# Kernel tuning notes

Hardware: AMD Instinct MI355X
Metric: run time of the kernel (lower is better)

Reference implementation:

```python
import math
import jax
import jax.numpy as jnp
from jax import lax
import numpy as np


D_MODEL = 1024
BATCH = 2
SEQ = 16384
DEPTH = 2
DEC_BATCH = 16
DEC_SEQ = 2048

PLE_DIM = 256
D_FF = 2816
ROPE_THETA = 10000.0
NORM_EPS = 1e-6
Q_BLOCK = 128
N_BRANCH = 4
BRANCH_WIDTH = 256
NEG_BIG = -1e30

MLA_HEADS = 4
MLA_Q_RANK = 256
MLA_KV_RANK = 128
MLA_NOPE = 64
MLA_ROPE = 32
MLA_V = 64

DIFF_HEADS = 4
DIFF_HD = 32
DIFF_VD = 2 * DIFF_HD
DIFF_QK = 2 * DIFF_HEADS * DIFF_HD
DIFF_V_COLS = DIFF_HEADS * DIFF_VD

DN_HEADS = 4
DN_DK = 64
DN_DV = 64
DN_CONV = 5
DN_CHUNK = 64
DN_QKV = DN_HEADS * (2 * DN_DK + DN_DV)

DIL_GROUPS = ((128, 1), (512, 4), (2048, 16))
DIL_HEADS = 4
DIL_HD = 64
DIL_COLS = len(DIL_GROUPS) * DIL_HEADS * DIL_HD

IN_SIZES = (MLA_Q_RANK, MLA_KV_RANK, MLA_ROPE,
            DIFF_QK, DIFF_QK, DIFF_V_COLS,
            DN_QKV, DN_HEADS, DN_HEADS, DN_HEADS, DN_HEADS, DN_HEADS * DN_DV,
            DIL_COLS, DIL_COLS, DIL_COLS)
IN_COLS = sum(IN_SIZES)


def rmsnorm(x, g):
    xf = x.astype(jnp.float32)
    y = xf * lax.rsqrt(jnp.mean(xf * xf, axis=-1, keepdims=True) + NORM_EPS)
    return (y * g.astype(jnp.float32)).astype(x.dtype)


def l2norm(x):
    return x * lax.rsqrt(jnp.sum(x * x, axis=-1, keepdims=True) + NORM_EPS)


def swiglu(x, w1, w3, w2):
    return (jax.nn.silu(x @ w1) * (x @ w3)) @ w2


def rope(x):
    S, d = x.shape[1], x.shape[-1]
    inv = ROPE_THETA ** (-jnp.arange(0, d, 2, dtype=jnp.float32) / d)
    ang = jnp.arange(S, dtype=jnp.float32)[:, None] * inv[None, :]
    cos = jnp.cos(ang)[None, :, None, :]
    sin = jnp.sin(ang)[None, :, None, :]
    xf = x.astype(jnp.float32)
    x1, x2 = xf[..., : d // 2], xf[..., d // 2:]
    return jnp.concatenate([x1 * cos - x2 * sin, x2 * cos + x1 * sin], axis=-1).astype(x.dtype)


def split_cols(t, sizes):
    offs = np.cumsum(sizes)[:-1].tolist()
    return jnp.split(t, offs, axis=-1)


def softmax_attention(q, k, v, scale):
    B, S, H, dk = q.shape
    nb = S // Q_BLOCK
    qb = jnp.moveaxis(q.reshape(B, nb, Q_BLOCK, H, dk), 1, 0)

    def block(qi):
        s = jnp.einsum('bqhd,bkhd->bhqk', qi, k, preferred_element_type=jnp.float32) * scale
        p = jax.nn.softmax(s, axis=-1).astype(v.dtype)
        return jnp.einsum('bhqk,bkhe->bqhe', p, v)

    o = lax.map(block, qb)
    return jnp.moveaxis(o, 0, 1).reshape(B, S, H, v.shape[-1])


def mla_mixer(c_q, c_kv, k_r, q_norm, kv_norm, w_uq, w_ukv):
    B, S, _ = c_q.shape
    q = (rmsnorm(c_q, q_norm) @ w_uq).reshape(B, S, MLA_HEADS, MLA_NOPE + MLA_ROPE)
    q = jnp.concatenate([q[..., :MLA_NOPE], rope(q[..., MLA_NOPE:])], axis=-1)
    kv = (rmsnorm(c_kv, kv_norm) @ w_ukv).reshape(B, S, MLA_HEADS, MLA_NOPE + MLA_V)
    k_nope, v = kv[..., :MLA_NOPE], kv[..., MLA_NOPE:]
    k_rope = rope(k_r[:, :, None, :])
    k = jnp.concatenate([k_nope, jnp.broadcast_to(k_rope, (B, S, MLA_HEADS, MLA_ROPE))], axis=-1)
    o = softmax_attention(q, k, v, (MLA_NOPE + MLA_ROPE) ** -0.5)
    return o.reshape(B, S, MLA_HEADS * MLA_V)


def diff_mixer(q, k, v, lam, subln, lambda_init):
    B, S, _ = q.shape
    H, d = DIFF_HEADS, DIFF_HD
    q = rope(q.reshape(B, S, 2 * H, d)).reshape(B, S, H, 2, d)
    k = rope(k.reshape(B, S, 2 * H, d)).reshape(B, S, H, 2, d)
    v = v.reshape(B, S, H, DIFF_VD)
    lf = lam.astype(jnp.float32)
    lambda_full = jnp.exp(jnp.sum(lf[0] * lf[1])) - jnp.exp(jnp.sum(lf[2] * lf[3])) + lambda_init
    nb = S // Q_BLOCK
    qb = jnp.moveaxis(q.reshape(B, nb, Q_BLOCK, H, 2, d), 1, 0)

    def block(qi):
        s = jnp.einsum('bqhmd,bkhmd->bhmqk', qi, k, preferred_element_type=jnp.float32) * d ** -0.5
        p = jax.nn.softmax(s, axis=-1)
        a = (p[:, :, 0] - lambda_full * p[:, :, 1]).astype(v.dtype)
        return jnp.einsum('bhqk,bkhe->bqhe', a, v)

    o = jnp.moveaxis(lax.map(block, qb), 0, 1).reshape(B, S, H, DIFF_VD)
    o = rmsnorm(o, subln) * (1.0 - lambda_init)
    return o.reshape(B, S, H * DIFF_VD)


def short_conv(x, w):
    K, C = w.shape
    pad = (K - 1) // 2
    return lax.conv_general_dilated(x, w[:, None, :].astype(x.dtype), window_strides=(1,),
                                    padding=[(pad, pad)], dimension_numbers=('NWC', 'WIO', 'NWC'),
                                    feature_group_count=C)


def gated_delta_chunked(q, k, v, beta, g):
    B, S, H, dk = q.shape
    dv = v.shape[-1]
    C = DN_CHUNK
    N = S // C

    def chunks(t):
        return jnp.swapaxes(t.reshape((B, N, C) + t.shape[2:]), 2, 3)

    qc, kc, vc, bc = chunks(q), chunks(k), chunks(v), chunks(beta)
    gc = jnp.cumsum(chunks(g), axis=-1)
    idx = jnp.arange(C)
    incl = idx[:, None] >= idx[None, :]
    strict = idx[:, None] > idx[None, :]
    decay = jnp.exp(jnp.where(incl, gc[..., :, None] - gc[..., None, :], -jnp.inf))
    kb = kc * bc[..., None]
    a_mat = jnp.where(strict, jnp.einsum('bnhid,bnhjd->bnhij', kb, kc) * decay, 0.0)
    t_mat = a_mat + jnp.eye(C, dtype=a_mat.dtype)
    rhs = jnp.concatenate([vc * bc[..., None], kb * jnp.exp(gc)[..., None]], axis=-1)
    sol = lax.linalg.triangular_solve(t_mat, rhs, left_side=True, lower=True, unit_diagonal=True)
    u, w = sol[..., :dv], sol[..., dv:]
    intra = jnp.einsum('bnhid,bnhjd->bnhij', qc, kc) * decay
    q_dec = qc * jnp.exp(gc)[..., None]
    k_dec = kc * jnp.exp(gc[..., -1:] - gc)[..., None]
    g_last = jnp.exp(gc[..., -1])

    def step(state, xs):
        u_i, w_i, q_i, k_i, a_i, gl = xs
        v_new = u_i - jnp.einsum('bhcd,bhde->bhce', w_i, state)
        o_i = jnp.einsum('bhcd,bhde->bhce', q_i, state) + jnp.einsum('bhij,bhje->bhie', a_i, v_new)
        state = state * gl[..., None, None] + jnp.einsum('bhcd,bhce->bhde', k_i, v_new)
        return state, o_i

    xs = tuple(jnp.moveaxis(t, 1, 0) for t in (u, w, q_dec, k_dec, intra, g_last))
    state0 = jnp.zeros((B, H, dk, dv), jnp.float32)
    _, o = lax.scan(step, state0, xs)
    return jnp.transpose(o, (1, 0, 3, 2, 4)).reshape(B, S, H, dv)


def deltanet_mixer(qkv, a_f, b_f, a_b, b_b, z, conv_w, a_log, dt_bias, out_norm):
    B, S, _ = qkv.shape
    H = DN_HEADS
    act = jax.nn.silu(short_conv(qkv, conv_w))
    q, k, v = jnp.split(act, [H * DN_DK, 2 * H * DN_DK], axis=-1)
    q = l2norm(q.reshape(B, S, H, DN_DK).astype(jnp.float32)) * DN_DK ** -0.5
    k = l2norm(k.reshape(B, S, H, DN_DK).astype(jnp.float32))
    v = v.reshape(B, S, H, DN_DV).astype(jnp.float32)
    al = a_log.astype(jnp.float32)
    dtb = dt_bias.astype(jnp.float32)
    beta_f = jax.nn.sigmoid(b_f.astype(jnp.float32))
    g_f = -jnp.exp(al[0]) * jax.nn.softplus(a_f.astype(jnp.float32) + dtb[0])
    beta_b = jax.nn.sigmoid(b_b.astype(jnp.float32))
    g_b = -jnp.exp(al[1]) * jax.nn.softplus(a_b.astype(jnp.float32) + dtb[1])
    flip = lambda t: jnp.flip(t, axis=1)
    o_f = gated_delta_chunked(q, k, v, beta_f, g_f)
    o_b = flip(gated_delta_chunked(flip(q), flip(k), flip(v), flip(beta_b), flip(g_b)))
    o = rmsnorm(o_f + o_b, out_norm) * jax.nn.silu(z.reshape(B, S, H, DN_DV).astype(jnp.float32))
    return o.reshape(B, S, H * DN_DV).astype(qkv.dtype)


def dilated_window_attention(q, k, v, dilation, radius):
    B, S, H, d = q.shape
    L = S // dilation
    blk = radius
    nb = -(-L // blk)
    Lp = nb * blk
    Bp = B * dilation

    def by_residue(t):
        return jnp.transpose(t.reshape(B, L, dilation, H, d), (0, 2, 1, 3, 4)).reshape(Bp, L, H, d)

    qr = jnp.pad(by_residue(q), ((0, 0), (0, Lp - L), (0, 0), (0, 0))).reshape(Bp, nb, blk, H, d)

    def windows(t):
        tb = jnp.pad(by_residue(t), ((0, 0), (blk, Lp - L + blk), (0, 0), (0, 0))).reshape(Bp, nb + 2, blk, H, d)
        return jnp.concatenate([tb[:, :-2], tb[:, 1:-1], tb[:, 2:]], axis=2)

    kw, vw = windows(k), windows(v)
    s = jnp.einsum('bnqhd,bnkhd->bnhqk', qr, kw, preferred_element_type=jnp.float32) * d ** -0.5
    bi = jnp.arange(nb)[:, None, None] * blk
    t_idx = bi + jnp.arange(blk)[None, :, None]
    u_idx = bi - blk + jnp.arange(3 * blk)[None, None, :]
    valid = (jnp.abs(u_idx - t_idx) <= radius) & (u_idx >= 0) & (u_idx < L)
    s = jnp.where(valid[None, :, None], s, NEG_BIG)
    m = jnp.max(s, axis=-1, keepdims=True)
    e = jnp.exp(s - m)
    den = jnp.sum(e, axis=-1, keepdims=True)
    o = jnp.einsum('bnhqk,bnkhd->bnqhd', (e / den).astype(vw.dtype), vw)
    lse = (m + jnp.log(den))[..., 0]
    o = o.reshape(Bp, Lp, H, d)[:, :L]
    o = jnp.transpose(o.reshape(B, dilation, L, H, d), (0, 2, 1, 3, 4)).reshape(B, S, H, d)
    lse = jnp.transpose(lse, (0, 1, 3, 2)).reshape(Bp, Lp, H)[:, :L]
    lse = jnp.transpose(lse.reshape(B, dilation, L, H), (0, 2, 1, 3)).reshape(B, S, H)
    return o, lse


def dilated_mixer(q, k, v):
    B, S, _ = q.shape
    G = len(DIL_GROUPS)
    q = rope(q.reshape(B, S, G * DIL_HEADS, DIL_HD)).reshape(B, S, G, DIL_HEADS, DIL_HD)
    k = rope(k.reshape(B, S, G * DIL_HEADS, DIL_HD)).reshape(B, S, G, DIL_HEADS, DIL_HD)
    v = v.reshape(B, S, G, DIL_HEADS, DIL_HD)
    outs, lses = [], []
    for gi, (window, dilation) in enumerate(DIL_GROUPS):
        o_g, lse_g = dilated_window_attention(q[:, :, gi], k[:, :, gi], v[:, :, gi], dilation,
                                              window // (2 * dilation))
        outs.append(o_g.astype(jnp.float32))
        lses.append(lse_g)
    alpha = jax.nn.softmax(jnp.stack(lses, axis=0), axis=0)
    o = jnp.sum(alpha[..., None] * jnp.stack(outs, axis=0), axis=0)
    return o.reshape(B, S, DIL_HEADS * DIL_HD).astype(q.dtype)


def encoder_layer(x, p_l, w, li):
    x = x + 0.5 * swiglu(rmsnorm(x, w['norm_ff1']), w['ff1_w1'], w['ff1_w3'], w['ff1_w2'])
    h = rmsnorm(x, w['norm_mix'])
    (cq, ckv, kr, bq, bk, bv, cqkv, caf, cbf, cab, cbb, cz, dq, dk, dv) = split_cols(h @ w['w_in'], IN_SIZES)
# ... rest of the reference not shown
```

## Files before the change

kernel.hip:

```cpp
#include <hip/hip_runtime.h>
#include <hip/hip_cooperative_groups.h>
#include <stdint.h>
#include <stdio.h>
namespace cg = cooperative_groups;

typedef unsigned short bf16_t;
using bf16x8 = __attribute__((ext_vector_type(8))) short;
using bf16x4 = __attribute__((ext_vector_type(4))) short;
using f32x16 = __attribute__((ext_vector_type(16))) float;
using f32x4 = __attribute__((ext_vector_type(4))) float;
using u32x4 = __attribute__((ext_vector_type(4))) unsigned;
using u32x2 = __attribute__((ext_vector_type(2))) unsigned;

#define DI __device__ __forceinline__
#define MFMA32(a, b, c) __builtin_amdgcn_mfma_f32_32x32x16_bf16((a), (b), (c), 0, 0, 0)
#define MFMA16(a, b, c) __builtin_amdgcn_mfma_f32_16x16x32_bf16((a), (b), (c), 0, 0, 0)

constexpr int TG = 32768;
constexpr int NPR = 4608;
constexpr float EPS = 1e-6f;
constexpr float LOG2E = 1.4426950408889634f;
constexpr int C_CQ = 0, C_CKV = 256, C_BQ = 384, C_BK = 640, C_BV = 896, C_DNQKV = 1152, C_Z = 1920,
              C_DQ = 2176, C_DK = 2944, C_DV = 3712;
constexpr size_t MiB = 1048576;
constexpr size_t OFF_WB = 0, OFF_TAB = 57 * MiB, OFF_CNT = 63 * MiB, OFF_N = 64 * MiB, OFF_PR = 128 * MiB,
                 OFF_Q = 416 * MiB, OFF_K = 440 * MiB, OFF_V = 464 * MiB, OFF_AB = 480 * MiB, OFF_OD = 482 * MiB,
                 OFF_LSE = 530 * MiB, OFF_OF = 532 * MiB, OFF_OB = 548 * MiB, WS_NEED = 564 * MiB;
constexpr size_t W_FF1_1 = 0, W_FF1_3 = 2883584, W_FF1_2 = 5767168, W_IN = 8650752, W_UQ = 13369344,
                 W_UKV = 13467648, W_G = 13533184, W_B = 17727488, W_O = 18776064, W_FF2_1 = 19824640,
                 W_FF2_3 = 22708224, W_FF2_2 = 25591808, W_PG = 28475392, W_PP = 29523968;
constexpr size_t LDS_BYTES = 78336;

struct Params {
  const float* x_in[2];
  const float* p_in[2];
  const float *norm_ff1, *ff1_w1, *ff1_w3, *ff1_w2, *norm_mix, *w_in, *mla_q_norm, *mla_kv_norm, *mla_w_uq,
      *mla_w_ukv, *diff_lambda, *diff_subln, *dn_conv, *dn_a_log, *dn_dt_bias, *dn_out_norm, *w_branch, *w_gate,
      *w_out, *norm_ff2, *ff2_w1, *ff2_w3, *ff2_w2, *norm_ple, *ple_gate, *ple_proj, *norm_final;
  float* x;
  char* ws;
  long long big_ws;
};

typedef const __attribute__((address_space(4))) Params CParams;
DI CParams* launder(CParams* q) { asm volatile("" : "+s"(q)); return q; }

typedef __bf16 bf2_t __attribute__((ext_vector_type(2)));
typedef float f2_t __attribute__((ext_vector_type(2)));
DI bf16_t f2bf(float x) { return __builtin_bit_cast(bf16_t, (__bf16)x); }
DI float bf2f(bf16_t b) { return __uint_as_float(((unsigned)b) << 16); }
DI unsigned pack2(float a, float b) { f2_t v = {a, b}; return __builtin_bit_cast(unsigned, __builtin_convertvector(v, bf2_t)); }
DI float wave_sum(float v) {
#pragma unroll
  for (int o = 32; o > 0; o >>= 1) v += __shfl_xor(v, o);
  return v;
}
DI float sigmoidf_(float x) { return 1.f / (1.f + __expf(-x)); }
DI float siluf_(float x) { return x / (1.f + __expf(-x)); }
DI float exp2_(float x) { return __builtin_amdgcn_exp2f(x); }
DI int opq() { int z; asm volatile("v_mov_b32 %0, 0" : "=v"(z)); return z; }
DI int crow(int r, int h2) { return (r & 3) + 8 * (r >> 2) + 4 * h2; }
DI bf16x8 pack8(float a0, float a1, float a2, float a3, float a4, float a5, float a6, float a7) {
  u32x4 u;
  u.x = pack2(a0, a1); u.y = pack2(a2, a3); u.z = pack2(a4, a5); u.w = pack2(a6, a7);
  return __builtin_bit_cast(bf16x8, u);
}
DI bf16x8 ld2x4(const bf16_t* p0, const bf16_t* p1) {
  u32x2 a = *(const u32x2*)p0, b = *(const u32x2*)p1;
  u32x4 u; u.x = a.x; u.y = a.y; u.z = b.x; u.w = b.y;
  return __builtin_bit_cast(bf16x8, u);
}
DI void store8bf(bf16_t* dst, const float* v) {
  u32x4 u; u.x = pack2(v[0], v[1]); u.y = pack2(v[2], v[3]); u.z = pack2(v[4], v[5]); u.w = pack2(v[6], v[7]);
  *(u32x4*)dst = u;
}

struct MatDesc { const float* src; bf16_t* dst; int K, ldsrc, Ndst, map; const float* rowscale; };

DI int map_col(int map, int n) {
  if (map == 0) return n;
  if (map == 1) {
    if (n < 384) return n;
    if (n < 1920) return n + 32;
    if (n < 4480) return n + 48;
    if (n < 4512) return n - 4480 + 384;
    if (n < 4528) return n - 4512 + 1952;
    return -1;
  }
  if (n < 256) return (n >> 6) * 96 + (n & 63);
  return ((n - 256) >> 5) * 96 + 64 + ((n - 256) & 31);
}

DI MatDesc get_mat(CParams& p, int l, int id) {
  bf16_t* wb = (bf16_t*)(p.ws + OFF_WB);
  MatDesc d; d.map = 0; d.rowscale = nullptr;
  const size_t FF = (size_t)1024 * 2816;
  switch (id) {
    case 0: d.src = p.ff1_w1 + l * FF; d.dst = wb + W_FF1_1; d.K = 1024; d.ldsrc = 2816; d.Ndst = 2816; break;
    case 1: d.src = p.ff1_w3 + l * FF; d.dst = wb + W_FF1_3; d.K = 1024; d.ldsrc = 2816; d.Ndst = 2816; break;
    case 2: d.src = p.ff1_w2 + l * FF; d.dst = wb + W_FF1_2; d.K = 2816; d.ldsrc = 1024; d.Ndst = 1024; break;
    case 3: d.src = p.w_in + (size_t)l * 1024 * 4528; d.dst = wb + W_IN; d.K = 1024; d.ldsrc = 4528; d.Ndst = 4608; d.map = 1; break;
    case 4: d.src = p.mla_w_uq + (size_t)l * 256 * 384; d.dst = wb + W_UQ; d.K = 256; d.ldsrc = 384; d.Ndst = 384; d.map = 2; d.rowscale = p.mla_q_norm + l * 256; break;
    case 5: d.src = p.mla_w_ukv + (size_t)l * 128 * 512; d.dst = wb + W_UKV; d.K = 128; d.ldsrc = 512; d.Ndst = 512; d.rowscale = p.mla_kv_norm + l * 128; break;
    case 6: case 7: case 8: case 9:
      d.src = p.w_gate + (size_t)(l * 4 + id - 6) * 1048576; d.dst = wb + W_G + (size_t)(id - 6) * 1048576; d.K = 1024; d.ldsrc = 1024; d.Ndst = 1024; break;
    case 10: case 11: case 12: case 13:
      d.src = p.w_branch + (size_t)(l * 4 + id - 10) * 262144; d.dst = wb + W_B + (size_t)(id - 10) * 262144; d.K = 256; d.ldsrc = 1024; d.Ndst = 1024; break;
    case 14: d.src = p.w_out + (size_t)l * 1048576; d.dst = wb + W_O; d.K = 1024; d.ldsrc = 1024; d.Ndst = 1024; break;
    case 15: d.src = p.ff2_w1 + l * FF; d.dst = wb + W_FF2_1; d.K = 1024; d.ldsrc = 2816; d.Ndst = 2816; break;
    case 16: d.src = p.ff2_w3 + l * FF; d.dst = wb + W_FF2_3; d.K = 1024; d.ldsrc = 2816; d.Ndst = 2816; break;
    case 17: d.src = p.ff2_w2 + l * FF; d.dst = wb + W_FF2_2; d.K = 2816; d.ldsrc = 1024; d.Ndst = 1024; break;
    case 18: d.src = p.ple_gate + (size_t)l * 1048576; d.dst = wb + W_PG; d.K = 1024; d.ldsrc = 1024; d.Ndst = 1024; break;
    default: d.src = p.ple_proj + (size_t)l * 262144; d.dst = wb + W_PP; d.K = 256; d.ldsrc = 1024; d.Ndst = 1024; break;
// ... 4 lines not shown
DI void phase_convert(CParams& p, int l, char* lds) {
  float* T = (float*)lds;
  const int tid = threadIdx.x + opq();
  for (int id = 0; id < 20; ++id) {
    MatDesc d = get_mat(p, l, id);
    const int nkt = d.K >> 6, nnt = d.Ndst >> 6, nt_all = nkt * nnt;
    for (int t = blockIdx.x; t < nt_all; t += gridDim.x) {
      const int kt = t / nnt, nt = t % nnt;
      __syncthreads();
      {
        const int nl = tid & 63;
        const int sc = map_col(d.map, nt * 64 + nl);
#pragma unroll 4
        for (int i = 0; i < 16; ++i) {
          const int kl = (tid >> 6) + 4 * i;
          const int k = kt * 64 + kl;
          float v = 0.f;
          if (sc >= 0) v = d.src[(size_t)k * d.ldsrc + sc];
          if (d.rowscale) v *= d.rowscale[k];
          T[kl * 65 + nl] = v;
        }
      }
      __syncthreads();
      {
        const int kl = tid & 63;
#pragma unroll 4
        for (int i = 0; i < 16; ++i) {
          const int nl = (tid >> 6) + 4 * i;
          d.dst[(size_t)(nt * 64 + nl) * d.K + kt * 64 + kl] = f2bf(T[kl * 65 + nl]);
        }
      }
    }
  }
}

DI void phase_init(CParams& p, char* lds) {
  const size_t gtid = (size_t)blockIdx.x * 256 + threadIdx.x + opq(), gn = (size_t)gridDim.x * 256;
  {
    float2* t32 = (float2*)(p.ws + OFF_TAB);
    float2* t64 = (float2*)(p.ws + OFF_TAB + 2 * MiB);
    for (size_t i = gtid; i < (size_t)16384 * 48; i += gn) {
      const int pos = (int)(i / 48), f = (int)(i % 48);
      float inv;
      if (f < 16) inv = exp2f(-(float)f * (13.287712379549449f / 16.f));
      else inv = exp2f(-(float)(f - 16) * (13.287712379549449f / 32.f));
      const float ang = (float)pos * inv;
      const double xd = (double)ang;
      const double n = rint(xd * 0.15915494309189535);
      const float rf = (float)(xd - n * 6.283185307179586);
      float2 cs; cs.x = __cosf(rf); cs.y = __sinf(rf);
      if (f < 16) t32[(size_t)pos * 16 + f] = cs; else t64[(size_t)pos * 32 + (f - 16)] = cs;
    }
  }
  if (blockIdx.x == 0 && threadIdx.x < 64) ((int*)(p.ws + OFF_CNT))[threadIdx.x] = 0;
  phase_convert(p, 0, lds);
}

DI void phase_norm(const float* __restrict__ x, const float* __restrict__ g, bf16_t* __restrict__ dst,
                           const float* __restrict__ psrc, bf16_t* __restrict__ pdst) {
  const int tidq = threadIdx.x + opq(); const int wave = tidq >> 6, lane = tidq & 63;
  for (int r = blockIdx.x * 4 + wave; r < TG; r += gridDim.x * 4) {
    const float4* xr = (const float4*)(x + (size_t)r * 1024);
    float4 v[4];
    float ss = 0.f;
#pragma unroll
    for (int i = 0; i < 4; ++i) { v[i] = xr[lane + 64 * i]; ss += v[i].x * v[i].x + v[i].y * v[i].y + v[i].z * v[i].z + v[i].w * v[i].w; }
    ss = wave_sum(ss);
    const float rs = rsqrtf(ss * (1.f / 1024.f) + EPS);
#pragma unroll
    for (int i = 0; i < 4; ++i) {
      const float4 gg = ((const float4*)g)[lane + 64 * i];
      u32x2 o; o.x = pack2(v[i].x * rs * gg.x, v[i].y * rs * gg.y); o.y = pack2(v[i].z * rs * gg.z, v[i].w * rs * gg.w);
      ((u32x2*)(dst + (size_t)r * 1024))[lane + 64 * i] = o;
    }
    if (psrc) {
      const float4 pv = ((const float4*)(psrc + (size_t)r * 256))[lane];
      u32x2 o; o.x = pack2(pv.x, pv.y); o.y = pack2(pv.z, pv.w);
      ((u32x2*)(pdst + (size_t)r * 256))[lane] = o;
    }
  }
}

DI void phase_final_norm(float* __restrict__ x, const float* __restrict__ g) {
  const int tidq = threadIdx.x + opq(); const int wave = tidq >> 6, lane = tidq & 63;
  for (int r = blockIdx.x * 4 + wave; r < 2 * TG; r += gridDim.x * 4) {
    float4* xr = (float4*)(x + (size_t)r * 1024);
    float4 v[4];
    float ss = 0.f;
#pragma unroll
    for (int i = 0; i < 4; ++i) { v[i] = xr[lane + 64 * i]; ss += v[i].x * v[i].x + v[i].y * v[i].y + v[i].z * v[i].z + v[i].w * v[i].w; }
    ss = wave_sum(ss);
    const float rs = rsqrtf(ss * (1.f / 1024.f) + EPS);
#pragma unroll
    for (int i = 0; i < 4; ++i) {
      const float4 gg = ((const float4*)g)[lane + 64 * i];
      float4 o; o.x = v[i].x * rs * gg.x; o.y = v[i].y * rs * gg.y; o.z = v[i].z * rs * gg.z; o.w = v[i].w * rs * gg.w;
      xr[lane + 64 * i] = o;
    }
  }
}

template <int NI, int NB>
DI void gemm_main(f32x16 (&acc0)[2][NI], f32x16 (&acc1)[2][NI], const bf16_t* __restrict__ A, int lda,
                  const bf16_t* __restrict__ B0, const bf16_t* __restrict__ B1, int ldb, int K, char* lds) {
  const int tid = threadIdx.x + opq(), lane = tid & 63, w = tid >> 6, wm = w >> 1, wn = w & 1, l31 = lane & 31, h2 = lane >> 5;
  bf16_t* As = (bf16_t*)lds;
  bf16_t* B0s = As + 128 * 72;
// ... 377 lines not shown
    bf16_t* Ks = (bf16_t*)(lds + st * STAGE);
    bf16_t* Vs = Ks + 64 * KR;
#pragma unroll
    for (int i = 0; i < KN; ++i) {
      const int ci = tid + 256 * i, row = ci / KCH, c = ci % KCH;
      *(u32x4*)(Ks + row * KR + c * 8) = rk[i];
    }
#pragma unroll
    for (int i = 0; i < 2; ++i) {
      const int ci = tid + 256 * i, row = ci >> 3, c = ci & 7;
      *(u32x4*)(Vs + row * 72 + c * 8) = rv[i];
    }
  };
  const int trq = (lane & 15) >> 2, trp = lane & 3, trblk = (lane >> 4) & 1;
  const int troff = (4 * h2 + trq) * 72 + 16 * trblk + 4 * trp;
  __syncthreads();
  gload(0);
  swrite(0);
  if (ntiles > 1) gload(1);
  for (int kt = 0; kt < ntiles; ++kt) {
    __syncthreads();
    if (kt + 1 < ntiles) swrite((kt + 1) & 1);
    if (kt + 2 < ntiles) gload(kt + 2);
    const bf16_t* Ks = (const bf16_t*)(lds + (kt & 1) * STAGE);
    const bf16_t* Vs = Ks + 64 * KR;
    f32x16 Sx[2];
#pragma unroll
    for (int j = 0; j < 2; ++j)
#pragma unroll
      for (int r = 0; r < 16; ++r) Sx[j][r] = 0.f;
#pragma unroll
    for (int ks = 0; ks < DK / 16; ++ks)
#pragma unroll
      for (int j = 0; j < 2; ++j) {
        const bf16x8 kf = *(const bf16x8*)(Ks + (32 * j + l31) * KR + 16 * ks + 8 * h2);
        Sx[j] = MFMA32(kf, qf[ks], Sx[j]);
      }
    if (BAND) {
#pragma unroll
      for (int j = 0; j < 2; ++j)
#pragma unroll
        for (int r = 0; r < 16; ++r) {
          const int u = u0 + 64 * kt + 32 * j + crow(r, h2);
          const int d = u - tq;
          const bool valid = (d <= 64) && (d >= -64) && (u >= 0) && (u < L);
          Sx[j][r] = valid ? Sx[j][r] : -1e30f;
        }
    }
    float mx = Sx[0][0];
#pragma unroll
    for (int j = 0; j < 2; ++j)
#pragma unroll
      for (int r = 0; r < 16; ++r) mx = fmaxf(mx, Sx[j][r]);
    mx = fmaxf(mx, __shfl_xor(mx, 32));
    const float mn = fmaxf(m, mx);
    const float alpha = exp2_(m - mn);
    const bool grew = mn > m;
    m = mn;
    float ls = 0.f;
#pragma unroll
    for (int j = 0; j < 2; ++j)
#pragma unroll
      for (int r = 0; r < 16; ++r) { const float pv = exp2_(Sx[j][r] - mn); Sx[j][r] = pv; ls += pv; }
    l = l * alpha + ls;
    if (__any(grew)) {
#pragma unroll
      for (int t = 0; t < 2; ++t)
#pragma unroll
        for (int r = 0; r < 16; ++r) O[t][r] *= alpha;
    }
#pragma unroll
    for (int j = 0; j < 2; ++j)
#pragma unroll
      for (int s = 0; s < 2; ++s) {
        const bf16x8 pf = pack8(Sx[j][8 * s], Sx[j][8 * s + 1], Sx[j][8 * s + 2], Sx[j][8 * s + 3], Sx[j][8 * s + 4],
                                Sx[j][8 * s + 5], Sx[j][8 * s + 6], Sx[j][8 * s + 7]);
#pragma unroll
        for (int t = 0; t < 2; ++t) {
          const bf16_t* vp = Vs + (32 * j + 16 * s) * 72 + 32 * t + troff;
          const bf16x8 vf = tr_pair(vp, vp + 8 * 72);
          O[t] = MFMA32(vf, pf, O[t]);
        }
      }
  }
}

DI void flash_loop_diff(f32x16 (&O0)[2], f32x16 (&O1)[2], float& m0, float& l0, float& m1, float& l1,
                        const bf16_t* __restrict__ qrow, const bf16_t* __restrict__ kbase, size_t kstride,
                        const bf16_t* __restrict__ vbase, size_t vstride, int ntiles, char* lds) {
  const int tid = threadIdx.x + opq(), lane = tid & 63, l31 = lane & 31, h2 = lane >> 5;
  constexpr int KR = 72;
  constexpr int STAGE = 64 * KR * 2 + 64 * 72 * 2;
  bf16x8 qf0[2], qf1[2];
#pragma unroll
  for (int ks = 0; ks < 2; ++ks) {
    qf0[ks] = *(const bf16x8*)(qrow + 16 * ks + 8 * h2);
    qf1[ks] = *(const bf16x8*)(qrow + 32 + 16 * ks + 8 * h2);
  }
  u32x4 rk[2], rv[2];
  auto gload = [&](int kt) {
#pragma unroll
    for (int i = 0; i < 2; ++i) {
      const int ci = tid + 256 * i, row = ci >> 3, c = ci & 7;
      const int rr = 64 * kt + row;
      rk[i] = *(const u32x4*)(kbase + (size_t)rr * kstride + c * 8);
      rv[i] = *(const u32x4*)(vbase + (size_t)rr * vstride + c * 8);
    }
  };
  auto swrite = [&](int st) {
    bf16_t* Ks = (bf16_t*)(lds + st * STAGE);
    bf16_t* Vs = Ks + 64 * KR;
#pragma unroll
    for (int i = 0; i < 2; ++i) {
      const int ci = tid + 256 * i, row = ci >> 3, c = ci & 7;
      *(u32x4*)(Ks + row * KR + c * 8) = rk[i];
      *(u32x4*)(Vs + row * 72 + c * 8) = rv[i];
    }
  };
  const int trq = (lane & 15) >> 2, trp = lane & 3, trblk = (lane >> 4) & 1;
  const int troff = (4 * h2 + trq) * 72 + 16 * trblk + 4 * trp;
  __syncthreads();
  gload(0);
  swrite(0);
  if (ntiles > 1) gload(1);
  for (int kt = 0; kt < ntiles; ++kt) {
    __syncthreads();
    if (kt + 1 < ntiles) swrite((kt + 1) & 1);
    if (kt + 2 < ntiles) gload(kt + 2);
    const bf16_t* Ks = (const bf16_t*)(lds + (kt & 1) * STAGE);
    const bf16_t* Vs = Ks + 64 * KR;
    bf16x8 pf[2][2][2];
#pragma unroll
    for (int mp = 0; mp < 2; ++mp) {
      f32x16 Sx[2];
#pragma unroll
      for (int j = 0; j < 2; ++j)
#pragma unroll
        for (int r = 0; r < 16; ++r) Sx[j][r] = 0.f;
#pragma unroll
      for (int ks = 0; ks < 2; ++ks)
#pragma unroll
        for (int j = 0; j < 2; ++j) {
          const bf16x8 kf = *(const bf16x8*)(Ks + (32 * j + l31) * KR + 32 * mp + 16 * ks + 8 * h2);
          Sx[j] = MFMA32(kf, mp == 0 ? qf0[ks] : qf1[ks], Sx[j]);
        }
      float& m = mp == 0 ? m0 : m1;
      float& l = mp == 0 ? l0 : l1;
      float mx = Sx[0][0];
#pragma unroll
      for (int j = 0; j < 2; ++j)
#pragma unroll
        for (int r = 0; r < 16; ++r) mx = fmaxf(mx, Sx[j][r]);
      mx = fmaxf(mx, __shfl_xor(mx, 32));
      const float mn = fmaxf(m, mx);
      const float alpha = exp2_(m - mn);
      const bool grew = mn > m;
      m = mn;
      float ls = 0.f;
#pragma unroll
      for (int j = 0; j < 2; ++j)
#pragma unroll
        for (int r = 0; r < 16; ++r) { const float pv = exp2_(Sx[j][r] - mn); Sx[j][r] = pv; ls += pv; }
      l = l * alpha + ls;
      if (__any(grew)) {
#pragma unroll
        for (int t = 0; t < 2; ++t)
#pragma unroll
          for (int r = 0; r < 16; ++r) { if (mp == 0) O0[t][r] *= alpha; else O1[t][r] *= alpha; }
      }
#pragma unroll
      for (int j = 0; j < 2; ++j)
#pragma unroll
        for (int s = 0; s < 2; ++s)
          pf[mp][j][s] = pack8(Sx[j][8 * s], Sx[j][8 * s + 1], Sx[j][8 * s + 2], Sx[j][8 * s + 3], Sx[j][8 * s + 4],
                               Sx[j][8 * s + 5], Sx[j][8 * s + 6], Sx[j][8 * s + 7]);
    }
#pragma unroll
    for (int j = 0; j < 2; ++j)
#pragma unroll
      for (int s = 0; s < 2; ++s)
#pragma unroll
        for (int t = 0; t < 2; ++t) {
          const bf16_t* vp = Vs + (32 * j + 16 * s) * 72 + 32 * t + troff;
          const bf16x8 vf = tr_pair(vp, vp + 8 * 72);
          O0[t] = MFMA32(vf, pf[0][j][s], O0[t]);
          O1[t] = MFMA32(vf, pf[1][j][s], O1[t]);
        }
  }
}

DI void zeroO(f32x16 (&O)[2]) {
#pragma unroll
  for (int t = 0; t < 2; ++t)
#pragma unroll
    for (int r = 0; r < 16; ++r) O[t][r] = 0.f;
}

DI void store_o(bf16_t* dst, const f32x16 (&O)[2], int h2) {
#pragma unroll
  for (int t = 0; t < 2; ++t)
#pragma unroll
    for (int g = 0; g < 4; ++g) {
      u32x2 u; u.x = pack2(O[t][4 * g], O[t][4 * g + 1]); u.y = pack2(O[t][4 * g + 2], O[t][4 * g + 3]);
      *(u32x2*)(dst + 32 * t + 8 * g + 4 * h2) = u;
    }
}
// ... 228 lines not shown
          const int irow = d ? 63 - il : il;
          const bf16x8 afk = *(const bf16x8*)(Kimg + irow * 72 + 32 * ks + 8 * g4);
          KK[rt] = MFMA16(afk, bfk, KK[rt]);
        }
      }
      const float gcj = gcs[d * 64 + jl];
#pragma unroll
      for (int rt = 0; rt < 4; ++rt)
#pragma unroll
        for (int r = 0; r < 4; ++r) {
          const int i = 16 * rt + 4 * g4 + r;
          const float ee = __expf(fminf(gcs[d * 64 + i] - gcj, 0.f));
          Am[i * 68 + jl] = (i > jl) ? betas[d * 64 + i] * KK[rt][r] * ee : 0.f;
        }
    }
    __syncthreads();
    float xs[32];
#pragma unroll
    for (int q = 0; q < 32; ++q) xs[q] = 0.f;
    const int c = tid >> 1, half = tid & 1;
    {
      const float* Rc = (c < 64) ? (RU + c) : (RW + (c - 64));
      const float* Ah = Am + 4 * half;
#pragma unroll
      for (int i = 0; i < 64; ++i) {
        float part = 0.f;
#pragma unroll
        for (int q = 0; q < (i + 7) / 8; ++q) {
          const f32x4 a = *(const f32x4*)(Ah + i * 68 + 8 * q);
          part += a[0] * xs[4 * q] + a[1] * xs[4 * q + 1] + a[2] * xs[4 * q + 2] + a[3] * xs[4 * q + 3];
        }
        const float other = __int_as_float(__builtin_amdgcn_update_dpp(0, __float_as_int(part), 0xB1, 0xf, 0xf, true));
        const float xi = Rc[i * 64] - (part + other);
        const int loc = ((i >> 3) << 2) + (i & 3);
        if (((i >> 2) & 1) == 0) xs[loc] = (half == 0) ? xi : xs[loc];
        else xs[loc] = (half == 1) ? xi : xs[loc];
        if (i < 16 ? ((i & 7) == 7) : (i < 32 ? ((i & 3) == 3) : ((i & 1) == 1))) asm volatile("" ::: "memory");
      }
    }
    {
      bf16_t* UWg = (bf16_t*)(p.ws + DN_UW_OFF) + ((((size_t)bh * 2 + d) * NC + ch) * 8192);
      const float sgn = (c < 64) ? 1.f : -1.f;
      bf16_t* dst = UWg + ((c < 64) ? c : (4096 + c - 64));
#pragma unroll
      for (int loc = 0; loc < 32; ++loc) {
        const int i = (((loc >> 2) * 2 + half) << 2) + (loc & 3);
        dst[i * 64] = f2bf(sgn * xs[loc]);
      }
    }
  }
}

DI void dn_scan_chain(CParams& p, int it, int S, char* lds) {
  const int tid0 = threadIdx.x + opq();
  const int dir = it & 1, bh = it >> 1, h = bh & 3, b = bh >> 2;
  const int tokbase = b * S, NC = S / 64;
  bf16_t* OUT = (bf16_t*)(p.ws + (dir ? OFF_OB : OFF_OF));
  const bf16_t* QKg = (const bf16_t*)(p.ws + DN_QK_OFF) + (size_t)bh * NC * 8192;
  const bf16_t* UWg = (const bf16_t*)(p.ws + DN_UW_OFF) + (size_t)it * NC * 8192;
  const float* GCg = (const float*)(p.ws + DN_GC_OFF) + (size_t)it * NC * 64;
  bf16_t* Uimg = (bf16_t*)lds;
  bf16_t* Wn = Uimg + 4608;
  bf16_t* Qimg = Wn + 4608;
  bf16_t* Kimg = Qimg + 4608;
  bf16_t* Kt = Kimg + 4608;
  bf16_t* Iimg = Kt + 4608;
  float* gcs = (float*)(lds + 6 * 9216);
  f32x4 Sd[4];
#pragma unroll
  for (int t = 0; t < 4; ++t) Sd[t] = f32x4{0.f, 0.f, 0.f, 0.f};
  u32x4 ru[2], rw[2], rq[2], rk[2];
  float rg = 0.f;
  auto prefetch = [&](int cc_) {
    const int ch_ = dir ? (NC - 1 - cc_) : cc_;
    const int tp = tid0 + opq();
    const bf16_t* uw = UWg + (size_t)ch_ * 8192;
    const bf16_t* qk = QKg + (size_t)ch_ * 8192;
#pragma unroll
    for (int k = 0; k < 2; ++k) {
      const int ci = tp + 256 * k, row = ci >> 3, c8 = ci & 7;
      const int srow = dir ? 63 - row : row;
      ru[k] = *(const u32x4*)(uw + row * 64 + c8 * 8);
      rw[k] = *(const u32x4*)(uw + 4096 + row * 64 + c8 * 8);
      rq[k] = *(const u32x4*)(qk + srow * 64 + c8 * 8);
      rk[k] = *(const u32x4*)(qk + 4096 + srow * 64 + c8 * 8);
    }
    if (tp < 64) rg = GCg[(size_t)ch_ * 64 + tp];
  };
  prefetch(0);
  for (int cc = 0; cc < NC; ++cc) {
    const int tid = tid0 + opq(), lane = tid & 63, w = tid >> 6, l15 = lane & 15, g4 = lane >> 4;
    const int e_col = 16 * w + l15;
    const int ch = dir ? (NC - 1 - cc) : cc;
    const int s0 = ch * 64;
    __syncthreads();
#pragma unroll
    for (int k = 0; k < 2; ++k) {
      const int ci = tid + 256 * k, row = ci >> 3, c8 = ci & 7;
      *(u32x4*)(Uimg + row * 72 + c8 * 8) = ru[k];
      *(u32x4*)(Wn + row * 72 + c8 * 8) = rw[k];
      *(u32x4*)(Qimg + row * 72 + c8 * 8) = rq[k];
      *(u32x4*)(Kimg + row * 72 + c8 * 8) = rk[k];
      const unsigned uu[4] = {rk[k].x, rk[k].y, rk[k].z, rk[k].w};
#pragma unroll
      for (int e = 0; e < 4; ++e) {
        Kt[(8 * c8 + 2 * e) * 72 + row] = (bf16_t)(uu[e] & 0xffffu);
// ... 39 lines not shown
#pragma unroll
        for (int r = 0; r < 4; ++r) vn[rt][r] = bf2f(Uimg[(16 * rt + 4 * g4 + r) * 72 + e_col]);
        qs[rt] = f32x4{0.f, 0.f, 0.f, 0.f};
        iv[rt] = f32x4{0.f, 0.f, 0.f, 0.f};
#pragma unroll
        for (int ks = 0; ks < 2; ++ks) {
          const bf16_t* wp = Wn + (16 * rt + l15) * 72 + 32 * ks + 4 * g4;
          const bf16_t* qp = Qimg + (16 * rt + l15) * 72 + 32 * ks + 4 * g4;
          vn[rt] = MFMA16(ld2x4(wp, wp + 16), Bs[ks], vn[rt]);
          qs[rt] = MFMA16(ld2x4(qp, qp + 16), Bs[ks], qs[rt]);
        }
      }
      bf16x8 Bv[2];
#pragma unroll
      for (int ks = 0; ks < 2; ++ks)
        Bv[ks] = pack8(vn[2 * ks][0], vn[2 * ks][1], vn[2 * ks][2], vn[2 * ks][3], vn[2 * ks + 1][0], vn[2 * ks + 1][1],
                       vn[2 * ks + 1][2], vn[2 * ks + 1][3]);
#pragma unroll
      for (int rt = 0; rt < 4; ++rt)
#pragma unroll
        for (int ks = 0; ks < 2; ++ks) {
          const bf16_t* ip = Iimg + (16 * rt + l15) * 72 + 32 * ks + 4 * g4;
          iv[rt] = MFMA16(ld2x4(ip, ip + 16), Bv[ks], iv[rt]);
        }
      const float gc63 = gcs[63];
#pragma unroll
      for (int rt = 0; rt < 4; ++rt)
#pragma unroll
        for (int r = 0; r < 4; ++r) {
          const int pos = 16 * rt + 4 * g4 + r;
          const float o = qs[rt][r] * __expf(gcs[pos]) + iv[rt][r];
          const int i = dir ? 63 - pos : pos;
          OUT[((size_t)tokbase + s0 + i) * 256 + h * 64 + e_col] = f2bf(o);
          vn[rt][r] *= __expf(gc63 - gcs[pos]);
        }
      bf16x8 Bv2[2];
#pragma unroll
      for (int ks = 0; ks < 2; ++ks)
        Bv2[ks] = pack8(vn[2 * ks][0], vn[2 * ks][1], vn[2 * ks][2], vn[2 * ks][3], vn[2 * ks + 1][0], vn[2 * ks + 1][1],
                        vn[2 * ks + 1][2], vn[2 * ks + 1][3]);
      const float gl = __expf(gc63);
#pragma unroll
      for (int dt = 0; dt < 4; ++dt) {
#pragma unroll
        for (int r = 0; r < 4; ++r) Sd[dt][r] *= gl;
#pragma unroll
        for (int ks = 0; ks < 2; ++ks) {
          const bf16_t* kp = Kt + (16 * dt + l15) * 72 + 32 * ks + 4 * g4;
          Sd[dt] = MFMA16(ld2x4(kp, kp + 16), Bv2[ks], Sd[dt]);
        }
      }
    }
  }
}

DI void phase_combine(CParams& p, int layer, const float* __restrict__ xg) {
  const int tidq = threadIdx.x + opq(); const int wave = tidq >> 6, lane = tidq & 63;
  const bf16_t* PR = (const bf16_t*)(p.ws + OFF_PR);
  const bf16_t* OD = (const bf16_t*)(p.ws + OFF_OD);
  const float* LSE = (const float*)(p.ws + OFF_LSE);
  const bf16_t* OFb = (const bf16_t*)(p.ws + OFF_OF);
  const bf16_t* OBb = (const bf16_t*)(p.ws + OFF_OB);
  bf16_t* Y = (bf16_t*)(p.ws + OFF_N);
  bf16_t* Np = (bf16_t*)(p.ws + OFF_Q);
  const float* gmix = p.norm_mix + layer * 1024;
  const float* gdn = p.dn_out_norm + layer * 64;
  const int head = lane >> 4;
  for (int r = blockIdx.x * 4 + wave; r < TG; r += gridDim.x * 4) {
    {
      float lg[3];
#pragma unroll
      for (int g = 0; g < 3; ++g) lg[g] = LSE[((size_t)g * TG + r) * 4 + head];
      const float mx = fmaxf(lg[0], fmaxf(lg[1], lg[2]));
      float wg[3], den = 0.f;
#pragma unroll
      for (int g = 0; g < 3; ++g) { wg[g] = exp2_(lg[g] - mx); den += wg[g]; }
      const float id = 1.f / den;
      float o[4] = {0.f, 0.f, 0.f, 0.f};
#pragma unroll
      for (int g = 0; g < 3; ++g) {
        const u32x2 u = ((const u32x2*)(OD + ((size_t)g * TG + r) * 256))[lane];
        const float c = wg[g] * id;
        o[0] += c * __uint_as_float(u.x << 16); o[1] += c * __uint_as_float(u.x & 0xffff0000u);
        o[2] += c * __uint_as_float(u.y << 16); o[3] += c * __uint_as_float(u.y & 0xffff0000u);
      }
      u32x2 ou; ou.x = pack2(o[0], o[1]); ou.y = pack2(o[2], o[3]);
      ((u32x2*)(Y + (size_t)r * 1024 + 768))[lane] = ou;
    }
    {
      const u32x2 uf = ((const u32x2*)(OFb + (size_t)r * 256))[lane];
      const u32x2 ub = ((const u32x2*)(OBb + (size_t)r * 256))[lane];
      const u32x2 uz = ((const u32x2*)(PR + (size_t)r * NPR + C_Z))[lane];
      float o[4], z[4];
      o[0] = __uint_as_float(uf.x << 16) + __uint_as_float(ub.x << 16);
      o[1] = __uint_as_float(uf.x & 0xffff0000u) + __uint_as_float(ub.x & 0xffff0000u);
      o[2] = __uint_as_float(uf.y << 16) + __uint_as_float(ub.y << 16);
      o[3] = __uint_as_float(uf.y & 0xffff0000u) + __uint_as_float(ub.y & 0xffff0000u);
      z[0] = __uint_as_float(uz.x << 16); z[1] = __uint_as_float(uz.x & 0xffff0000u);
      z[2] = __uint_as_float(uz.y << 16); z[3] = __uint_as_float(uz.y & 0xffff0000u);
      float ss = o[0] * o[0] + o[1] * o[1] + o[2] * o[2] + o[3] * o[3];
      ss += __shfl_xor(ss, 1); ss += __shfl_xor(ss, 2); ss += __shfl_xor(ss, 4); ss += __shfl_xor(ss, 8);
      const float rs = rsqrtf(ss * (1.f / 64.f) + EPS);
      const float4 gg = ((const float4*)gdn)[lane & 15];
      u32x2 ou;
      ou.x = pack2(o[0] * rs * gg.x * siluf_(z[0]), o[1] * rs * gg.y * siluf_(z[1]));
      ou.y = pack2(o[2] * rs * gg.z * siluf_(z[2]), o[3] * rs * gg.w * siluf_(z[3]));
// ... 87 lines not shown
#define REP_GEMM 1
#endif
__global__ void __launch_bounds__(256, 2) mega(Params pk) {
  extern __shared__ __attribute__((aligned(16))) char lds[];
  __shared__ uint4 sh_words;
  cg::grid_group grid = cg::this_grid();
  CParams* kp = (CParams*)__builtin_amdgcn_kernarg_segment_ptr();
  if (threadIdx.x == 0) sh_words = make_uint4(0u, 0u, 0u, 0u);
  __syncthreads();
  XcdBarrier xb;
  { CParams& p = *launder(kp); xb = xcd_barrier_post((unsigned*)(p.ws + OFF_BAR), (volatile LAS unsigned*)&sh_words); }
#define s_item (((volatile int*)&sh_words)[2])
#define GSYNC() xcd_barrier(xb)
#define PP_ CParams& p = *launder(kp); const bf16_t* wb = (const bf16_t*)(p.ws + OFF_WB); bf16_t* Nb = (bf16_t*)(p.ws + OFF_N); \
            bf16_t* PRb = (bf16_t*)(p.ws + OFF_PR); bf16_t* Npb = (bf16_t*)(p.ws + OFF_Q); bf16_t* PB = (bf16_t*)(p.ws + OFF_OD); \
            float* xg = p.x + (size_t)grp * TG * 1024; (void)wb; (void)Nb; (void)PRb; (void)Npb; (void)PB; (void)xg;
  { CParams& p = *launder(kp); phase_init(p, lds); }
  grid.sync();
  for (int layer = 0; layer < 2; ++layer) {
    if (layer > 0) { CParams& p = *launder(kp); phase_convert(p, layer, lds); GSYNC(); }
    for (int grp = 0; grp < 2; ++grp) {
      const int S = grp ? 2048 : 16384, B = grp ? 16 : 2;
      const float* xsrc0 = nullptr;
      { CParams& p = *launder(kp); xsrc0 = layer == 0 ? p.x_in[grp] : p.x + (size_t)grp * TG * 1024; }
      { PP_ phase_norm(xsrc0, p.norm_ff1 + layer * 1024, Nb, nullptr, nullptr); }
      GSYNC();
      for (int rep = 0; rep < REP_GEMM; ++rep) {
        { PP_ phase_ffn_a(Nb, wb + W_FF1_1, wb + W_FF1_3, PRb, lds); }
        GSYNC();
      }
      { PP_ phase_gemm_resid(PRb, 2816, wb + W_FF1_2, xsrc0, xg, 0.5f, lds); }
      GSYNC();
      { PP_ phase_norm(xg, p.norm_mix + layer * 1024, Nb, nullptr, nullptr); }
      GSYNC();
      for (int rep = 0; rep < REP_GEMM; ++rep) {
        { PP_ phase_proj(p, Nb, wb + W_IN, S, lds); }
        GSYNC();
      }
      {
        PP_
        int* c0 = (int*)(p.ws + OFF_CNT) + (layer * 2 + grp) * 4;
        for (;;) {
          __syncthreads();
          if (threadIdx.x == 0) s_item = atomicAdd(c0, 1);
          __syncthreads();
          const int it = s_item;
          if (it >= 2048) break;
          dn_prep_item(p, layer, it, S, lds);
        }
      }
      GSYNC();
      {
        PP_
        int* c1 = (int*)(p.ws + OFF_CNT) + (layer * 2 + grp) * 4 + 1;
        const int nDN = B * 8, nDilX2 = p.big_ws ? 3072 : 0, total = nDN + 1024 + nDilX2;
        for (;;) {
          __syncthreads();
          if (threadIdx.x == 0) s_item = atomicAdd(c1, 1);
          __syncthreads();
          int it = s_item;
          if (it >= total) break;
          if (it < nDN) { dn_scan_chain(p, it, S, lds); continue; }
          it -= nDN;
          if (it < 1024) { diff_item(p, layer, it, S, lds); continue; }
          dil_item(p, it - 1024, S, B, lds);
        }
      }
      GSYNC();
      {
        PP_
        int* c2 = (int*)(p.ws + OFF_CNT) + (layer * 2 + grp) * 4 + 2;
        const int nDil = p.big_ws ? 0 : 3072, total = nDil + 256 * 7;
        for (;;) {
          __syncthreads();
          if (threadIdx.x == 0) s_item = atomicAdd(c2, 1);
          __syncthreads();
          int it = s_item;
          if (it >= total) break;
          if (it < nDil) { dil_item(p, it, S, B, lds); continue; }
          it -= nDil;
          mla_up_tile(p, it / 7, it % 7, S, lds);
        }
      }
      GSYNC();
      {
        PP_
        int* c3 = (int*)(p.ws + OFF_CNT) + (layer * 2 + grp) * 4 + 3;
        for (;;) {
          __syncthreads();
          if (threadIdx.x == 0) s_item = atomicAdd(c3, 1);
          __syncthreads();
          const int it = s_item;
          if (it >= 1024) break;
          mla_item(p, it, S, lds);
        }
      }
      GSYNC();
      { PP_ phase_combine(p, layer, xg); }
      GSYNC();
      for (int rep = 0; rep < REP_GEMM; ++rep) {
        { PP_ phase_merge(Npb, Nb, wb + W_G, wb + W_B, PRb, lds); }
        GSYNC();
      }
      { PP_ phase_gemm_resid(PRb, 1024, wb + W_O, xg, xg, 1.0f, lds); }
      GSYNC();
      { PP_ phase_norm(xg, p.norm_ff2 + layer * 1024, Nb, nullptr, nullptr); }
      GSYNC();
      for (int rep = 0; rep < REP_GEMM; ++rep) {
        { PP_ phase_ffn_a(Nb, wb + W_FF2_1, wb + W_FF2_3, PRb, lds); }
        GSYNC();
      }
      { PP_ phase_gemm_resid(PRb, 2816, wb + W_FF2_2, xg, xg, 0.5f, lds); }
      GSYNC();
      { PP_ phase_norm(xg, p.norm_ple + layer * 1024, Nb, p.p_in[grp] + (size_t)layer * TG * 256, PB); }
      GSYNC();
      { PP_ phase_ple(Nb, PB, wb + W_PG, wb + W_PP, xg, lds); }
      GSYNC();
    }
  }
  { CParams& p = *launder(kp); phase_final_norm(p.x, p.norm_final); }
}

extern "C" void kernel_launch(void* const* d_in, const int* in_sizes, int n_in, void* d_out, int out_size, void* d_ws,
                              size_t ws_size, hipStream_t stream) {
  (void)in_sizes; (void)n_in; (void)out_size;
  Params p{};
  p.x_in[0] = (const float*)d_in[0]; p.x_in[1] = (const float*)d_in[1];
  p.p_in[0] = (const float*)d_in[2]; p.p_in[1] = (const float*)d_in[3];
  p.norm_ff1 = (const float*)d_in[4]; p.ff1_w1 = (const float*)d_in[5]; p.ff1_w3 = (const float*)d_in[6];
  p.ff1_w2 = (const float*)d_in[7]; p.norm_mix = (const float*)d_in[8]; p.w_in = (const float*)d_in[9];
  p.mla_q_norm = (const float*)d_in[10]; p.mla_kv_norm = (const float*)d_in[11]; p.mla_w_uq = (const float*)d_in[12];
  p.mla_w_ukv = (const float*)d_in[13]; p.diff_lambda = (const float*)d_in[14]; p.diff_subln = (const float*)d_in[15];
  p.dn_conv = (const float*)d_in[16]; p.dn_a_log = (const float*)d_in[17]; p.dn_dt_bias = (const float*)d_in[18];
  p.dn_out_norm = (const float*)d_in[19]; p.w_branch = (const float*)d_in[20]; p.w_gate = (const float*)d_in[21];
  p.w_out = (const float*)d_in[22]; p.norm_ff2 = (const float*)d_in[23]; p.ff2_w1 = (const float*)d_in[24];
  p.ff2_w3 = (const float*)d_in[25]; p.ff2_w2 = (const float*)d_in[26]; p.norm_ple = (const float*)d_in[27];
  p.ple_gate = (const float*)d_in[28]; p.ple_proj = (const float*)d_in[29]; p.norm_final = (const float*)d_in[30];
  p.x = (float*)d_out;
  p.ws = (char*)d_ws;
  p.big_ws = (ws_size >= WS_BIG) ? 1 : 0;
  static int grid_blocks = 0;
  if (!grid_blocks) {
    int dev = 0, cus = 0, per_cu = 0;
    hipGetDevice(&dev);
    hipDeviceGetAttribute(&cus, hipDeviceAttributeMultiprocessorCount, dev);
    hipFuncSetAttribute((const void*)mega, hipFuncAttributeMaxDynamicSharedMemorySize, (int)LDS_BYTES);
    hipOccupancyMaxActiveBlocksPerMultiprocessor(&per_cu, mega, 256, LDS_BYTES);
// ... 13 lines not shown
```

Baseline: 20.16 ms.

## Partition attention work queues per XCD-affine pair and prioritize DeltaNet scans

Splits the diff-attention and MLA dynamic work queues into eight sub-queues keyed by (batch,head) pair groups. Each block starts on the sub-queue matching its blockIdx mod 8, so items sharing K/V tend to land on the same XCD's L2, and blocks then steal from the other sub-queues. The DeltaNet scan chains get their own queue and run at raised wave priority so these long serial chains start first. The cross-half max reduction now uses permlane32_swap instead of a shuffle, and all 256 counters are zeroed at init to cover the new counter slots.

New measurement: 19.77 ms. No clear change (-2.0%).

```diff
diff --git a/kernel.hip b/kernel.hip
--- a/kernel.hip
+++ b/kernel.hip
@@ -59,6 +59,10 @@
 DI float siluf_(float x) { return x / (1.f + __expf(-x)); }
 DI float exp2_(float x) { return __builtin_amdgcn_exp2f(x); }
 DI int opq() { int z; asm volatile("v_mov_b32 %0, 0" : "=v"(z)); return z; }
+DI float xhalf_max(float v) {
+  const auto r = __builtin_amdgcn_permlane32_swap(__float_as_uint(v), __float_as_uint(v), false, false);
+  return fmaxf(__uint_as_float(r[0]), __uint_as_float(r[1]));
+}
 DI int crow(int r, int h2) { return (r & 3) + 8 * (r >> 2) + 4 * h2; }
 DI bf16x8 pack8(float a0, float a1, float a2, float a3, float a4, float a5, float a6, float a7) {
   u32x4 u;
@@ -169,7 +173,7 @@
       if (f < 16) t32[(size_t)pos * 16 + f] = cs; else t64[(size_t)pos * 32 + (f - 16)] = cs;
     }
   }
-  if (blockIdx.x == 0 && threadIdx.x < 64) ((int*)(p.ws + OFF_CNT))[threadIdx.x] = 0;
+  if (blockIdx.x == 0) ((int*)(p.ws + OFF_CNT))[threadIdx.x] = 0;
   phase_convert(p, 0, lds);
 }
 
@@ -653,7 +657,7 @@
     for (int j = 0; j < 2; ++j)
 #pragma unroll
       for (int r = 0; r < 16; ++r) mx = fmaxf(mx, Sx[j][r]);
-    mx = fmaxf(mx, __shfl_xor(mx, 32));
+    mx = xhalf_max(mx);
     const float mn = fmaxf(m, mx);
     const float alpha = exp2_(m - mn);
     const bool grew = mn > m;
@@ -752,7 +756,7 @@
       for (int j = 0; j < 2; ++j)
 #pragma unroll
         for (int r = 0; r < 16; ++r) mx = fmaxf(mx, Sx[j][r]);
-      mx = fmaxf(mx, __shfl_xor(mx, 32));
+      mx = xhalf_max(mx);
       const float mn = fmaxf(m, mx);
       const float alpha = exp2_(m - mn);
       const bool grew = mn > m;
@@ -1087,6 +1091,7 @@
 }
 
 DI void dn_scan_chain(CParams& p, int it, int S, char* lds) {
+  __builtin_amdgcn_s_setprio(3);
   const int tid0 = threadIdx.x + opq();
   const int dir = it & 1, bh = it >> 1, h = bh & 3, b = bh >> 2;
   const int tokbase = b * S, NC = S / 64;
@@ -1232,6 +1237,7 @@
       }
     }
   }
+  __builtin_amdgcn_s_setprio(0);
 }
 
 DI void phase_combine(CParams& p, int layer, const float* __restrict__ xg) {
@@ -1425,18 +1431,36 @@
       GSYNC();
       {
         PP_
-        int* c1 = (int*)(p.ws + OFF_CNT) + (layer * 2 + grp) * 4 + 1;
-        const int nDN = B * 8, nDilX2 = p.big_ws ? 3072 : 0, total = nDN + 1024 + nDilX2;
+        int* cb = (int*)(p.ws + OFF_CNT) + 64 + (layer * 2 + grp) * 32;
+        const int nDN = B * 8, nDil = p.big_ws ? 3072 : 0;
+        const int lgq = grp ? 4 : 7;
         for (;;) {
           __syncthreads();
-          if (threadIdx.x == 0) s_item = atomicAdd(c1, 1);
+          if (threadIdx.x == 0) s_item = atomicAdd(cb, 1);
           __syncthreads();
-          int it = s_item;
-          if (it >= total) break;
-          if (it < nDN) { dn_scan_chain(p, it, S, lds); continue; }
-          it -= nDN;
-          if (it < 1024) { diff_item(p, layer, it, S, lds); continue; }
-          dil_item(p, it - 1024, S, B, lds);
+          const int it = s_item;
+          if (it >= nDN) break;
+          dn_scan_chain(p, it, S, lds);
+        }
+        for (int xo = 0; xo < 8; ++xo) {
+          const int xq = (blockIdx.x + xo) & 7;
+          for (;;) {
+            __syncthreads();
+            if (threadIdx.x == 0) s_item = atomicAdd(cb + 8 + xq, 1);
+            __syncthreads();
+            const int j = s_item;
+            if (j >= 128) break;
+            const int pair = xq + 8 * (j >> lgq), qb = j & ((1 << lgq) - 1);
+            diff_item(p, layer, (pair << lgq) + qb, S, lds);
+          }
+        }
+        for (;;) {
+          __syncthreads();
+          if (threadIdx.x == 0) s_item = atomicAdd(cb + 1, 1);
+          __syncthreads();
+          const int it = s_item;
+          if (it >= nDil) break;
+          dil_item(p, it, S, B, lds);
         }
       }
       GSYNC();
@@ -1458,14 +1482,19 @@
       GSYNC();
       {
         PP_
-        int* c3 = (int*)(p.ws + OFF_CNT) + (layer * 2 + grp) * 4 + 3;
-        for (;;) {
-          __syncthreads();
-          if (threadIdx.x == 0) s_item = atomicAdd(c3, 1);
-          __syncthreads();
-          const int it = s_item;
-          if (it >= 1024) break;
-          mla_item(p, it, S, lds);
+        int* cb = (int*)(p.ws + OFF_CNT) + 64 + (layer * 2 + grp) * 32 + 16;
+        const int lgq = grp ? 4 : 7;
+        for (int xo = 0; xo < 8; ++xo) {
+          const int xq = (blockIdx.x + xo) & 7;
+          for (;;) {
+            __syncthreads();
+            if (threadIdx.x == 0) s_item = atomicAdd(cb + xq, 1);
+            __syncthreads();
+            const int j = s_item;
+            if (j >= 128) break;
+            const int pair = xq + 8 * (j >> lgq), qb = j & ((1 << lgq) - 1);
+            mla_item(p, (pair << lgq) + qb, S, lds);
+          }
         }
       }
       GSYNC();
```
